# Performance work log

Measured on AMD Instinct MI355X. Metric: run time of the kernel, lower is better.

## Reference

```python
"""Two layers of a hybrid chunk-causal streaming encoder, one inference step for two request groups.

Layer: x += 0.5*SwiGLU1(RMSNorm(x)); x += W_out[concat(diffattn | multiscale pool | short gated conv)](RMSNorm(x)) with one combined
input projection W_in; x += 0.5*SwiGLU2(RMSNorm(x)). Final RMSNorm.

Inputs:
  x_prompt (BATCH, SEQ, D_MODEL), positions 0..SEQ-1, no history
  x_sample (DEC_BATCH, DEC_SEQ, D_MODEL), positions PAST_LEN..PAST_LEN+DEC_SEQ-1
  cache_k, cache_v (DEPTH, DEC_BATCH, PAST_LEN, A_HEADS, 2*A_HEAD_DIM): rotated keys [k1|k2] and values
  state_pool (DEPTH, DEC_BATCH, POOL_HIST, B_WIDTH): last 15 pooling-mixer input rows
  state_conv (DEPTH, DEC_BATCH, CONV_W-1, C_WIDTH): last 2 gated conv input rows
Returns (y_prompt, y_sample, k_prompt, v_prompt, pool_prompt, conv_prompt, k_sample, v_sample, pool_sample, conv_sample):
  y_prompt (BATCH, SEQ, D_MODEL); y_sample (DEC_BATCH, DEC_SEQ, D_MODEL)
  k_prompt, v_prompt (DEPTH, BATCH, SEQ, A_HEADS, 2*A_HEAD_DIM)
  pool_prompt (DEPTH, BATCH, POOL_HIST, B_WIDTH); conv_prompt (DEPTH, BATCH, CONV_W-1, C_WIDTH)
  k_sample, v_sample (DEPTH, DEC_BATCH, DEC_SEQ, A_HEADS, 2*A_HEAD_DIM)
  pool_sample (DEPTH, DEC_BATCH, POOL_HIST, B_WIDTH); conv_sample (DEPTH, DEC_BATCH, CONV_W-1, C_WIDTH)
"""
import math
import jax, jax.numpy as jnp
from jax import lax


D_MODEL = 1024
BATCH = 8
SEQ = 2048
DEPTH = 2
DEC_BATCH = 8
DEC_SEQ = 32
PAST_LEN = 4096

CHUNK = 64
QBLK = 128
D_MIX = D_MODEL
A_WIDTH = D_MIX // 2
A_HEAD_DIM = 64
A_HEADS = A_WIDTH // (2 * A_HEAD_DIM)
A_VDIM = 2 * A_HEAD_DIM
ATTN_SCALE = A_HEAD_DIM ** -0.5
B_WIDTH = D_MIX // 4
POOL_WINDOWS = (2, 4, 8, 16)
N_POOL_GROUPS = len(POOL_WINDOWS)
POOL_GROUP = B_WIDTH // N_POOL_GROUPS
POOL_HIST = max(POOL_WINDOWS) - 1
C_WIDTH = D_MIX // 4
CONV_W = 3
D_FF = 2816
ROPE_THETA = 10000.0
EPS = 1e-6
NEG_INF = -1e30
D_IN = 3 * A_WIDTH + B_WIDTH + 3 * C_WIDTH
SPLITS = [A_WIDTH, 2 * A_WIDTH, 3 * A_WIDTH, 3 * A_WIDTH + B_WIDTH,
          3 * A_WIDTH + B_WIDTH + C_WIDTH, 3 * A_WIDTH + B_WIDTH + 2 * C_WIDTH]


F32 = jnp.float32


def rmsnorm(x, g):
    xf = x.astype(F32)
    y = xf * lax.rsqrt(jnp.mean(xf * xf, axis=-1, keepdims=True) + EPS)
    return (y * g.astype(F32)).astype(x.dtype)


def swiglu(x, wg, wu, wd):
    return (jax.nn.silu(x @ wg) * (x @ wu)) @ wd


def rope(x, pos):
    half = A_HEAD_DIM // 2
    inv = jnp.power(ROPE_THETA, -jnp.arange(half, dtype=F32) / half)
    ang = pos.astype(F32)[:, None] * inv[None, :]
    cos = jnp.cos(ang)[None, :, None, None, :]
    sin = jnp.sin(ang)[None, :, None, None, :]
    xf = x.astype(F32)
    x1, x2 = xf[..., :half], xf[..., half:]
    return jnp.concatenate([x1 * cos - x2 * sin, x2 * cos + x1 * sin], axis=-1).astype(x.dtype)


def diff_attend(q, k, v, mask, lam):
    s = jnp.einsum('bqhcd,bkhcd->bhcqk', q.astype(F32), k) * ATTN_SCALE
    if mask is not None:
        s = jnp.where(mask, s, NEG_INF)
    p = jax.nn.softmax(s, axis=-1)
    a = p[:, :, 0] - lam * p[:, :, 1]
    return jnp.einsum('bhqk,bkhe->bqhe', a, v)


def pool_mix(u_ext, pos, w_pool, scale):
    bsz, tot, _ = u_ext.shape
    t = tot - POOL_HIST
    uf = u_ext.astype(F32)
    cs = jnp.concatenate([jnp.zeros((bsz, 1, B_WIDTH), F32), jnp.cumsum(uf, axis=1)], axis=1)
    cur = uf[:, POOL_HIST:]
    outs = []
    for gi, w in enumerate(POOL_WINDOWS):
        lo, hi = gi * POOL_GROUP, (gi + 1) * POOL_GROUP
        wsum = cs[:, POOL_HIST + 1:, lo:hi] - cs[:, POOL_HIST + 1 - w:POOL_HIST + 1 - w + t, lo:hi]
        cnt = jnp.minimum(pos + 1, w).astype(F32)[None, :, None]
        outs.append(wsum / cnt - cur[..., lo:hi])
    d = jnp.stack(outs, axis=2)
    y = jnp.einsum('btgc,gce->btge', d, w_pool.astype(F32)).reshape(bsz, t, B_WIDTH)
    return (y * scale.astype(F32)).astype(u_ext.dtype)


def short_conv(v_ext, w):
    t = v_ext.shape[1] - (CONV_W - 1)
    y = w[0] * v_ext[:, 0:t]
    for j in range(1, CONV_W):
        y = y + w[j] * v_ext[:, j:j + t]
    return y


def run_trunk(x, pos, cache_k, cache_v, state_pool, state_conv, p):
    bsz, t, _ = x.shape
    new_k, new_v, new_pool, new_conv = [], [], [], []
    for l in range(DEPTH):
        h = rmsnorm(x, p['norm_ffn1'][l])
        x = x + 0.5 * swiglu(h, p['ffn1_gate'][l], p['ffn1_up'][l], p['ffn1_down'][l])
        h = rmsnorm(x, p['norm_mix'][l])
        z = h @ p['w_in'][l]
        q, k, v, u, hc, bg, cg = jnp.split(z, SPLITS, axis=-1)
        q = rope(q.reshape(bsz, t, A_HEADS, 2, A_HEAD_DIM), pos)
        k = rope(k.reshape(bsz, t, A_HEADS, 2, A_HEAD_DIM), pos)
        v = v.reshape(bsz, t, A_HEADS, A_VDIM)
        lam_init = 0.8 - 0.6 * math.exp(-0.3 * l)
        lq1, lk1 = p['lambda_q1'][l].astype(F32), p['lambda_k1'][l].astype(F32)
        lq2, lk2 = p['lambda_q2'][l].astype(F32), p['lambda_k2'][l].astype(F32)
        lam = jnp.exp(jnp.sum(lq1 * lk1)) - jnp.exp(jnp.sum(lq2 * lk2)) + lam_init
        cv = cg * hc
        if cache_k is None:
            kf, vf = k.astype(F32), v.astype(F32)
            nblk = t // QBLK
            qb = q.reshape(bsz, nblk, QBLK, A_HEADS, 2, A_HEAD_DIM).swapaxes(0, 1)
            key_chunk = jnp.arange(t) // CHUNK

            def blk(args):
                qi, bi = args
                q_chunk = (bi * QBLK + jnp.arange(QBLK)) // CHUNK
                mask = key_chunk[None, :] <= q_chunk[:, None]
                return diff_attend(qi, kf, vf, mask, lam)

            o = lax.map(blk, (qb, jnp.arange(nblk)))
            o = o.swapaxes(0, 1).reshape(bsz, t, A_HEADS, A_VDIM)
            pool_ext = jnp.concatenate([jnp.zeros((bsz, POOL_HIST, B_WIDTH), u.dtype), u], axis=1)
            conv_ext = jnp.concatenate([jnp.zeros((bsz, CONV_W - 1, C_WIDTH), cv.dtype), cv], axis=1)
        else:
            past = cache_k.shape[2]
            ck = cache_k[l].reshape(bsz, past, A_HEADS, 2, A_HEAD_DIM)
            k_all = jnp.concatenate([ck.astype(F32), k.astype(F32)], axis=1)
            v_all = jnp.concatenate([cache_v[l].astype(F32), v.astype(F32)], axis=1)
            o = diff_attend(q, k_all, v_all, None, lam)
            pool_ext = jnp.concatenate([state_pool[l].astype(u.dtype), u], axis=1)
            conv_ext = jnp.concatenate([state_conv[l].astype(cv.dtype), cv], axis=1)
        o = rmsnorm(o, p['subln'][l]) * (1.0 - lam_init)
        y_attn = o.reshape(bsz, t, A_WIDTH).astype(x.dtype)
        y_pool = pool_mix(pool_ext, pos, p['pool_w'][l], p['pool_scale'][l])
        y_conv = bg * short_conv(conv_ext, p['conv_w'][l])
        mix = jnp.concatenate([y_attn, y_pool, y_conv], axis=-1) @ p['w_out'][l]
        x = x + mix
        h = rmsnorm(x, p['norm_ffn2'][l])
        x = x + 0.5 * swiglu(h, p['ffn2_gate'][l], p['ffn2_up'][l], p['ffn2_down'][l])
        new_k.append(k.reshape(bsz, t, A_HEADS, 2 * A_HEAD_DIM))
        new_v.append(v)
        new_pool.append(pool_ext[:, -POOL_HIST:])
        new_conv.append(conv_ext[:, -(CONV_W - 1):])
    x = rmsnorm(x, p['final_norm'])
    return x, jnp.stack(new_k), jnp.stack(new_v), jnp.stack(new_pool), jnp.stack(new_conv)


def setup_inputs(seed: int = 0) -> dict:
    key = jax.random.key(seed)
    ks = jax.random.split(key, 32)

    def nrm(k, shape, s):
        return jax.random.normal(k, shape, F32) * s

    def gain(k, shape):
        return 1.0 + 0.1 * jax.random.normal(k, shape, F32)

    return {
        'x_prompt': nrm(ks[0], (BATCH, SEQ, D_MODEL), 1.0),
        'x_sample': nrm(ks[1], (DEC_BATCH, DEC_SEQ, D_MODEL), 1.0),
        'cache_k': nrm(ks[2], (DEPTH, DEC_BATCH, PAST_LEN, A_HEADS, 2 * A_HEAD_DIM), 1.0),
        'cache_v': nrm(ks[3], (DEPTH, DEC_BATCH, PAST_LEN, A_HEADS, A_VDIM), 1.0),
        'state_pool': nrm(ks[4], (DEPTH, DEC_BATCH, POOL_HIST, B_WIDTH), 1.0),
        'state_conv': nrm(ks[5], (DEPTH, DEC_BATCH, CONV_W - 1, C_WIDTH), 1.0),
        'norm_ffn1': gain(ks[6], (DEPTH, D_MODEL)),
        'ffn1_gate': nrm(ks[7], (DEPTH, D_MODEL, D_FF), D_MODEL ** -0.5),
        'ffn1_up': nrm(ks[8], (DEPTH, D_MODEL, D_FF), D_MODEL ** -0.5),
        'ffn1_down': nrm(ks[9], (DEPTH, D_FF, D_MODEL), D_FF ** -0.5),
        'norm_mix': gain(ks[10], (DEPTH, D_MODEL)),
        'w_in': nrm(ks[11], (DEPTH, D_MODEL, D_IN), D_MODEL ** -0.5),
        'lambda_q1': nrm(ks[12], (DEPTH, A_HEAD_DIM), 0.1),
        'lambda_k1': nrm(ks[13], (DEPTH, A_HEAD_DIM), 0.1),
        'lambda_q2': nrm(ks[14], (DEPTH, A_HEAD_DIM), 0.1),
        'lambda_k2': nrm(ks[15], (DEPTH, A_HEAD_DIM), 0.1),
        'subln': gain(ks[16], (DEPTH, A_VDIM)),
        'pool_w': nrm(ks[17], (DEPTH, N_POOL_GROUPS, POOL_GROUP, POOL_GROUP), POOL_GROUP ** -0.5),
        'pool_scale': gain(ks[18], (DEPTH, B_WIDTH)),
        'conv_w': nrm(ks[19], (DEPTH, CONV_W, C_WIDTH), CONV_W ** -0.5),
        'w_out': nrm(ks[20], (DEPTH, D_MIX, D_MODEL), D_MIX ** -0.5),
        'norm_ffn2': gain(ks[21], (DEPTH, D_MODEL)),
        'ffn2_gate': nrm(ks[22], (DEPTH, D_MODEL, D_FF), D_MODEL ** -0.5),
        'ffn2_up': nrm(ks[23], (DEPTH, D_MODEL, D_FF), D_MODEL ** -0.5),
        'ffn2_down': nrm(ks[24], (DEPTH, D_FF, D_MODEL), D_FF ** -0.5),
        'final_norm': gain(ks[25], (D_MODEL,)),
    }


def reference(x_prompt, x_sample, cache_k, cache_v, state_pool, state_conv,
              norm_ffn1, ffn1_gate, ffn1_up, ffn1_down, norm_mix, w_in,
              lambda_q1, lambda_k1, lambda_q2, lambda_k2, subln, pool_w, pool_scale, conv_w,
              w_out, norm_ffn2, ffn2_gate, ffn2_up, ffn2_down, final_norm):
    p = {
        'norm_ffn1': norm_ffn1, 'ffn1_gate': ffn1_gate, 'ffn1_up': ffn1_up, 'ffn1_down': ffn1_down,
        'norm_mix': norm_mix, 'w_in': w_in,
        'lambda_q1': lambda_q1, 'lambda_k1': lambda_k1, 'lambda_q2': lambda_q2, 'lambda_k2': lambda_k2,
        'subln': subln, 'pool_w': pool_w, 'pool_scale': pool_scale, 'conv_w': conv_w, 'w_out': w_out,
        'norm_ffn2': norm_ffn2, 'ffn2_gate': ffn2_gate, 'ffn2_up': ffn2_up, 'ffn2_down': ffn2_down,
        'final_norm': final_norm,
    }
    pos_prompt = jnp.arange(x_prompt.shape[1], dtype=jnp.int32)
    pos_sample = PAST_LEN + jnp.arange(x_sample.shape[1], dtype=jnp.int32)
    y_prompt, k_prompt, v_prompt, pool_prompt, conv_prompt = run_trunk(
        x_prompt, pos_prompt, None, None, None, None, p)
    y_sample, k_sample, v_sample, pool_sample, conv_sample = run_trunk(
        x_sample, pos_sample, cache_k, cache_v, state_pool, state_conv, p)
    return (y_prompt, y_sample, k_prompt, v_prompt, pool_prompt, conv_prompt,
            k_sample, v_sample, pool_sample, conv_sample)
```

## Files before the change

kernel.hip:

```cpp
#include <hip/hip_runtime.h>
#include <hip/hip_cooperative_groups.h>
#include <cstdio>
#include <cstdint>
namespace pg8 {
#define PG8_LAS __attribute__((address_space(3)))
typedef unsigned short bf16_t;
typedef short bf16x8 __attribute__((ext_vector_type(8)));
typedef float f32x4 __attribute__((ext_vector_type(4)));
typedef unsigned u32x4 __attribute__((ext_vector_type(4)));
constexpr int BM = 256, BK = 64, HALF = 128, HTB = HALF * BK * 2  , STAGE_BYTES = 8 * HTB, NXCD = 8, WGM = 8;

__host__ __device__ __forceinline__ int lds_byte(int r, int c) { const int st = (r >> 4) * 2 + (c >> 5), rr = r & 15, cc = c & 31, ob = rr * 64 + cc * 2; return st * 1024 + (ob ^ (((ob >> 9) & 1) << 5)); }
__host__ __device__ __forceinline__ void stage_rc(int b, int& R, int& C) { const int st = b / 1024, sb = b % 1024, swz = sb ^ (((sb >> 9) & 1) << 5); R = (st >> 1) * 16 + swz / 64; C = (st & 1) * 32 + (swz % 64) / 2; }
__host__ __device__ __forceinline__ int perm32(int rho) { const int n = rho >> 4, i = rho & 15; return 8 * (i >> 2) + 4 * n + (i & 3); }

struct Unit { int pm, pn; };
struct Gemm { const bf16_t* A; const bf16_t* Bt; int M, N, K; };

struct StaticOrder {
    int nM, nN, nwg, G, c;
    __host__ __device__ void init(int M, int N, int G_, int c_) { nM = M / BM; nN = N / BM; nwg = nM * nN; G = G_; c = c_; }
    __host__ __device__ bool next(int i, Unit& u) const {
        const long L = (long)i * G + c; if (L >= nwg) return false;
        int wgid = (int)L; { const int q = nwg / NXCD, r = nwg % NXCD, xcd = wgid % NXCD, off = wgid / NXCD; wgid = (xcd < r ? xcd * (q + 1) : r * (q + 1) + (xcd - r) * q) + off; }
        const int nig = WGM * nN, gid = wgid / nig, fm = gid * WGM, gsz = (nM - fm) < WGM ? (nM - fm) : WGM;
        u.pm = fm + ((wgid % nig) % gsz); u.pn = (wgid % nig) / gsz; return true;
    }
    __device__ __forceinline__ void a_ready(const Unit&) const {}
    __device__ __forceinline__ void done(const Unit&) const {}
};

__device__ __forceinline__ unsigned cvt_pk_bf16(float lo, float hi) { unsigned r; asm volatile("v_cvt_pk_bf16_f32 %0, %1, %2" : "=v"(r) : "v"(lo), "v"(hi)); return r; }
typedef float f32x2 __attribute__((ext_vector_type(2)));
typedef unsigned u32x2 __attribute__((ext_vector_type(2)));
constexpr size_t WOFF_ROPE = (size_t)1 << 20, WOFF_QB = (size_t)215 << 20, WOFF_KB = (size_t)232 << 20, WOFF_VB = (size_t)249 << 20, WOFF_ZB = (size_t)266 << 20;
constexpr size_t OOFF_KP = 17039360, OOFF_VP = 33816576, OOFF_PP = 50593792, OOFF_KS = 50663424, OOFF_VS = 50925568, OOFF_PS = 51187712;
__device__ __forceinline__ float silu_mul(float g, float u) { const float e = __builtin_amdgcn_exp2f(-1.4426950408889634f * g); return g * u * __builtin_amdgcn_rcpf(1.0f + e); }
struct EpiSwiGLU {
    static constexpr bool PERM = true, AFTER_DRAIN = false;
    bf16_t* O; int ldc;
    __device__ __forceinline__ void operator()(const f32x4 (&acc)[2][2][4][2], const Unit& u, int wr, int wc, int fr, int fq) const {
        const int row0 = u.pm * BM + wr * 64 + fr; const int col0 = u.pn * 128 + wc * 32 + 8 * fq;
#pragma unroll
        for (int ai = 0; ai < 2; ++ai)
#pragma unroll
            for (int m = 0; m < 4; ++m) {
                bf16_t* p = O + (size_t)(row0 + ai * HALF + m * 16) * ldc + col0;
                const f32x4 g0 = acc[ai][0][m][0], g1 = acc[ai][0][m][1], u0 = acc[ai][1][m][0], u1 = acc[ai][1][m][1];
                u32x4 w;
                w.x = cvt_pk_bf16(silu_mul(g0[0], u0[0]), silu_mul(g0[1], u0[1])); w.y = cvt_pk_bf16(silu_mul(g0[2], u0[2]), silu_mul(g0[3], u0[3]));
                w.z = cvt_pk_bf16(silu_mul(g1[0], u1[0]), silu_mul(g1[1], u1[1])); w.w = cvt_pk_bf16(silu_mul(g1[2], u1[2]), silu_mul(g1[3], u1[3]));
                *(u32x4*)p = w;
                asm volatile("" ::: "memory");
            }
    }
};
struct EpiResid {
    static constexpr bool PERM = false, AFTER_DRAIN = false;
    const float* baseP; const float* baseS; float* out; float scale;
    __device__ __forceinline__ void operator()(const f32x4 (&acc)[2][2][4][2], const Unit& u, int wr, int wc, int fr, int fq) const {
        const int col0 = u.pn * BM + wc * 32 + 4 * fq;
#pragma unroll
        for (int ai = 0; ai < 2; ++ai)
#pragma unroll
            for (int m = 0; m < 4; ++m) {
                const int row = u.pm * BM + ai * HALF + wr * 64 + m * 16 + fr;
                const float* bp = (row < 16384) ? baseP + (size_t)row * 1024 : baseS + (size_t)(row - 16384) * 1024;
                float* op = out + (size_t)row * 1024;
#pragma unroll
                for (int bj = 0; bj < 2; ++bj)
#pragma unroll
                    for (int n = 0; n < 2; ++n) { const int c = col0 + bj * HALF + n * 16; const f32x4 b = *(const f32x4*)(bp + c); *(f32x4*)(op + c) = b + acc[ai][bj][m][n] * scale; }
                asm volatile("" ::: "memory");
            }
    }
};
struct EpiWin {
    static constexpr bool PERM = false, AFTER_DRAIN = false;
    unsigned char* ws; float* outp; int l; float qscale;
    __device__ __forceinline__ void operator()(const f32x4 (&acc)[2][2][4][2], const Unit& u, int wr, int wc, int fr, int fq) const {
        const int pn = u.pn;
        bf16_t* const Qb = (bf16_t*)(ws + WOFF_QB); bf16_t* const Kb = (bf16_t*)(ws + WOFF_KB); bf16_t* const Vb = (bf16_t*)(ws + WOFF_VB); bf16_t* const Zb = (bf16_t*)(ws + WOFF_ZB);
        const float* const rope = (const float*)(ws + WOFF_ROPE);
        float* const kP = outp + OOFF_KP + (size_t)l * 16384 * 512; float* const vP = outp + OOFF_VP + (size_t)l * 16384 * 512;
        float* const kS = outp + OOFF_KS + (size_t)l * 256 * 512; float* const vS = outp + OOFF_VS + (size_t)l * 256 * 512;
        float* const poolP = outp + OOFF_PP + (size_t)l * 8 * 15 * 256; float* const poolS = outp + OOFF_PS + (size_t)l * 8 * 15 * 256;
#pragma unroll
        for (int ai = 0; ai < 2; ++ai)
#pragma unroll
            for (int m = 0; m < 4; ++m) {
                const int row = u.pm * BM + ai * HALF + wr * 64 + m * 16 + fr;
                const bool smp = row >= 16384; const int rs = row - 16384;
                const int prow = smp ? 2048 + (rs & 31) : (row & 2047);
#pragma unroll
                for (int bj = 0; bj < 2; ++bj) {
                    const int dlo = 16 * (wc & 1) + 4 * fq, lc0 = 64 * (2 * bj + (wc >> 1)) + dlo;
                    const f32x4 a0 = acc[ai][bj][m][0], a1 = acc[ai][bj][m][1];
                    if (pn < 4) {
                        const f32x4 cs = *(const f32x4*)(rope + (size_t)prow * 64 + dlo), sn = *(const f32x4*)(rope + (size_t)prow * 64 + 32 + dlo);
                        const f32x4 r0 = a0 * cs - a1 * sn, r1 = a1 * cs + a0 * sn;
                        if (pn < 2) {
                            const int col = 256 * pn + lc0; bf16_t* q = Qb + (size_t)row * 512 + col;
                            u32x2 w0, w1; w0.x = cvt_pk_bf16(r0[0] * qscale, r0[1] * qscale); w0.y = cvt_pk_bf16(r0[2] * qscale, r0[3] * qscale);
                            w1.x = cvt_pk_bf16(r1[0] * qscale, r1[1] * qscale); w1.y = cvt_pk_bf16(r1[2] * qscale, r1[3] * qscale);
                            *(u32x2*)q = w0; *(u32x2*)(q + 32) = w1;
                        } else {
                            const int col = 256 * (pn - 2) + lc0; bf16_t* k = Kb + (size_t)row * 512 + col;
                            float* ko = smp ? kS + (size_t)rs * 512 + col : kP + (size_t)row * 512 + col;
                            *(f32x4*)ko = r0; *(f32x4*)(ko + 32) = r1;
// ... 351 lines not shown
    #pragma unroll
    for(int i=0;i<4;++i){const int row=i*8+(lane>>3),ch=lane&7; const u32x4 v=*(const u32x4*)(stg+row*64+ch*8); ATTN_STORE16(Ow+(long)row*PO+ch*8,v);} }
  asm volatile("s_waitcnt lgkmcnt(0)\n\ts_barrier":::"memory");
  #undef DMA_K
  #undef DMA_V
  #undef CMASK
  #undef START
  #undef RESC
  #undef ROT
}
#undef SBAR
#undef WAIT_BAR
}
namespace cg = cooperative_groups;
#define LAS __attribute__((address_space(3)))
typedef unsigned short bf16;
typedef unsigned v4u __attribute__((ext_vector_type(4)));
typedef unsigned v2u __attribute__((ext_vector_type(2)));
typedef float f32x4 __attribute__((ext_vector_type(4)));
typedef float f32x2 __attribute__((ext_vector_type(2)));
typedef float f32x16 __attribute__((ext_vector_type(16)));
typedef short bf16x8 __attribute__((ext_vector_type(8)));

constexpr int NWAVES = 8;
constexpr int D = 1024, MP = 16384, MS = 256, M = MP + MS, FF = 2816, DIN = 2560;
constexpr float EPS = 1e-6f;
constexpr float C2 = 0.125f * 1.4426950408889634f;
constexpr size_t OFF_Y = 0, OFF_KP = 17039360, OFF_VP = 33816576, OFF_PP = 50593792, OFF_CP = 50655232, OFF_KS = 50663424, OFF_VS = 50925568, OFF_PS = 51187712, OFF_CS = 51249152, OUT_TOTAL = 51257344;
constexpr size_t MiB = 1u << 20;
constexpr size_t WS_ROPE = 1 * MiB, WS_POOLWT = 2 * MiB, WS_W = 4 * MiB, WL = 40 * MiB;
constexpr size_t W_GU1 = 0, W_D1 = 11 * MiB, W_IN = 16 * MiB + MiB / 2, W_OUT = 21 * MiB + MiB / 2, W_GU2 = 23 * MiB + MiB / 2, W_D2 = 34 * MiB + MiB / 2;
constexpr size_t WS_X = 84 * MiB, WS_H = 149 * MiB, WS_MIX = 182 * MiB, WS_ACT = 215 * MiB;
constexpr size_t WS_QB = 215 * MiB, WS_KB = 232 * MiB, WS_VB = 249 * MiB, WS_ZB = 266 * MiB;
constexpr size_t WS_OB = 305 * MiB, WS_OPART = 338 * MiB, WS_ML = 347 * MiB, WS_END = 348 * MiB;
static_assert(WS_ROPE == pg8::WOFF_ROPE && WS_QB == pg8::WOFF_QB && WS_KB == pg8::WOFF_KB && WS_VB == pg8::WOFF_VB && WS_ZB == pg8::WOFF_ZB && OFF_KP == pg8::OOFF_KP && OFF_VP == pg8::OOFF_VP && OFF_PP == pg8::OOFF_PP && OFF_KS == pg8::OOFF_KS && OFF_VS == pg8::OOFF_VS && OFF_PS == pg8::OOFF_PS, "offsets");
static_assert(WS_ACT + (size_t)M * FF * 2 <= WS_OB && WS_ZB + (size_t)M * 1024 * 2 <= WS_OB && WS_X + (size_t)M * D * 4 <= WS_H && WS_H + (size_t)M * D * 2 <= WS_MIX && WS_MIX + (size_t)M * D * 2 <= WS_ACT, "ws map");
static_assert(WS_OB + (size_t)M * 1024 * 2 <= WS_OPART && WS_OPART + (size_t)32 * 2 * 9 * 32 * 128 * 4 <= WS_ML && WS_ML + (size_t)32 * 2 * 9 * 32 * 2 * 4 <= WS_END, "ws map 2");
constexpr int LDS_BYTES = 147456;

__device__ __forceinline__ unsigned pk2(float lo, float hi) { f32x2 v = {lo, hi}; typedef __bf16 b2 __attribute__((ext_vector_type(2))); b2 b = __builtin_convertvector(v, b2); return __builtin_bit_cast(unsigned, b); }
__device__ __forceinline__ float bf2f(unsigned short b) { return __builtin_bit_cast(float, (unsigned)b << 16); }
__device__ __forceinline__ bf16x8 pack8(f32x4 a, f32x4 b) { v4u w; w.x = pk2(a.x, a.y); w.y = pk2(a.z, a.w); w.z = pk2(b.x, b.y); w.w = pk2(b.z, b.w); return __builtin_bit_cast(bf16x8, w); }
__device__ __forceinline__ int crow(int r, int hi) { return (r & 3) + 8 * (r >> 2) + 4 * hi; }
__device__ __forceinline__ void xhalf_pair(float m, float& a, float& b) { a = m; b = m; asm volatile("s_nop 1\n\tv_permlane32_swap_b32 %0, %1\n\ts_nop 1" : "+v"(a), "+v"(b)); }
__device__ __forceinline__ float xhalf_max(float m) { float a, b; xhalf_pair(m, a, b); return fmaxf(a, b); }
__device__ __forceinline__ float xhalf_sum(float m) { float a, b; xhalf_pair(m, a, b); return a + b; }
template <int O> __device__ __forceinline__ float swz_xor(float v) { return __builtin_bit_cast(float, __builtin_amdgcn_ds_swizzle(__builtin_bit_cast(int, v), (O << 10) | 0x1f)); }
__device__ __forceinline__ float wave_sum(float v) {
    v += swz_xor<1>(v); v += swz_xor<2>(v); v += swz_xor<4>(v); v += swz_xor<8>(v); v += swz_xor<16>(v);
    return xhalf_sum(v);
}
#define LDS_WAIT() asm volatile("s_waitcnt lgkmcnt(0)" ::: "memory")

struct Params { const float* in[26]; float* out; unsigned char* ws; };
typedef const __attribute__((address_space(4))) unsigned char* karg_ptr;
__device__ __forceinline__ karg_ptr kargs() { karg_ptr k = (karg_ptr)__builtin_amdgcn_kernarg_segment_ptr(); asm volatile("" : "+s"(k)); return k; }
__device__ __forceinline__ const float* KIN(int i) { return *(const float* const __attribute__((address_space(4)))*)(kargs() + 8 * i); }
__device__ __forceinline__ float* KOUT() { return *(float* const __attribute__((address_space(4)))*)(kargs() + 8 * 26); }
__device__ __forceinline__ unsigned char* KWS() { return *(unsigned char* const __attribute__((address_space(4)))*)(kargs() + 8 * 27); }

template <int MODE> __device__ __forceinline__ int wmap(int nl, int row_off) {
    if (MODE == 0) return row_off + nl;
    if (MODE == 1) return (nl >> 7) * 256 + (nl & 127) + row_off;
    const int u = nl >> 8, lc = nl & 255, A = lc >> 6, n = (lc >> 5) & 1, B = (lc >> 4) & 1, f = lc & 15;
    return u * 256 + 128 * (A >> 1) + 32 * (2 * (A & 1) + B) + 16 * n + f;
}
template <int MODE> __device__ __forceinline__ void transpose_item(const float* W, int K, int N, bf16* WT, int row_off, LAS float* scr, int item, int lane) {
    const int nblk = N / 32, kb = item / nblk, nb = item % nblk, k0 = 64 * kb, n0 = 32 * nb;
#pragma unroll 8
    for (int i = 0; i < 32; ++i) { const int kk = 2 * i + (lane >> 5); scr[kk * 33 + (lane & 31)] = W[(size_t)(k0 + kk) * N + n0 + (lane & 31)]; }
    LDS_WAIT(); asm volatile("" ::: "memory");
// ... 29 lines not shown
    }
    bf16* pwt_ = (bf16*)(KWS() + WS_POOLWT);
    for (int i = gw * 64 + lane; i < 2 * 4 * 64 * 64; i += NGW * 64) {
        const int c = i & 63, e = (i >> 6) & 63, lg = i >> 12;
        pwt_[i] = (bf16)(pk2(KIN(17)[(size_t)lg * 4096 + c * 64 + e], 0.f) & 0xffffu);
    }
}
template <bool FINAL> __device__ __forceinline__ void norm_rows(const float* srcP, const float* srcS, const float* g, bf16* H, float* outf, int gw, int NGW, int lane) {
    const f32x4* g4 = (const f32x4*)g + lane;
    f32x4 gv[4];
#pragma unroll
    for (int j = 0; j < 4; ++j) gv[j] = g4[64 * j];
    for (int m = gw; m < M; m += NGW) {
        const float* xr = (m < MP) ? srcP + (size_t)m * D : srcS + (size_t)(m - MP) * D;
        const f32x4* x4 = (const f32x4*)xr + lane;
        f32x4 v[4]; float s = 0.f;
#pragma unroll
        for (int j = 0; j < 4; ++j) { v[j] = x4[64 * j]; s += (v[j].x * v[j].x + v[j].y * v[j].y) + (v[j].z * v[j].z + v[j].w * v[j].w); }
        const float rstd = 1.0f / sqrtf(wave_sum(s) * (1.0f / D) + EPS);
        if (FINAL) {
            f32x4* o4 = (f32x4*)(outf + (size_t)m * D) + lane;
#pragma unroll
            for (int j = 0; j < 4; ++j) o4[64 * j] = v[j] * rstd * gv[j];
        } else {
            v2u* o2 = (v2u*)(H + (size_t)m * D) + lane;
#pragma unroll
            for (int j = 0; j < 4; ++j) { const f32x4 y = v[j] * rstd * gv[j]; v2u w; w.x = pk2(y.x, y.y); w.y = pk2(y.z, y.w); o2[64 * j] = w; }
        }
    }
}
__device__ __forceinline__ f32x16 mfma32(bf16x8 a, bf16x8 b, f32x16 c) { return __builtin_amdgcn_mfma_f32_32x32x16_bf16(a, b, c, 0, 0, 0); }


__device__ __forceinline__ void skinny_gemm(LAS unsigned char* lds, const bf16* A, const bf16* Bt, int K, const float* base, float* out, float scale, int vcu, int G, int tid) {
    const int lane = tid & 63, r32 = lane & 31, hi = lane >> 5, wid = __builtin_amdgcn_readfirstlane(tid >> 6);
    LAS float* R = (LAS float*)lds;
    for (int tile = vcu; tile < 256; tile += G) {
        const int rt = tile >> 5, ct = tile & 31, kw = K >> 3, k0 = wid * kw;
        const bf16* ap = A + (size_t)(rt * 32 + r32) * K + k0 + hi * 8; const bf16* bp = Bt + (size_t)(ct * 32 + r32) * K + k0 + hi * 8;
        f32x16 acc;
#pragma unroll
        for (int r = 0; r < 16; ++r) acc[r] = 0.f;
#pragma unroll 4
        for (int ks = 0; ks < kw; ks += 16) { const bf16x8 a = *(const bf16x8*)(ap + ks), b = *(const bf16x8*)(bp + ks); acc = mfma32(a, b, acc); }
#pragma unroll
        for (int r = 0; r < 16; ++r) R[(wid * 32 + crow(r, hi)) * 32 + r32] = acc[r];
        __syncthreads();
        { const int e = tid * 2, row = e >> 5, col = e & 31; f32x2 s = {0.f, 0.f};
#pragma unroll
          for (int w = 0; w < 8; ++w) s += *(const LAS f32x2*)(R + (w * 32 + row) * 32 + col);
          const size_t o = (size_t)(rt * 32 + row) * 1024 + ct * 32 + col; const f32x2 bv = *(const f32x2*)(base + o); *(f32x2*)(out + o) = bv + s * scale; }
        __syncthreads();
    }
}

__device__ __forceinline__ void sample_piece(LAS unsigned char* lds, int pc, int l, const bf16* Qb, const float* cache_k, const float* cache_v, const float* knew, const float* vnew, float* OPART, float* MLP, int tid) {
    const int lane = tid & 63, r32 = lane & 31, hi = lane >> 5, wid = __builtin_amdgcn_readfirstlane(tid >> 6);
    const int b = pc >> 5, h = (pc >> 3) & 3, s = pc & 7;
    const bf16* qrow = Qb + (size_t)(MP + b * 32 + r32) * 512 + h * 128 + hi * 8;
    LAS float* ML = (LAS float*)lds;
    LAS float* FAC = (LAS float*)(lds + 4096);
    LAS float* OX = (LAS float*)(lds + 8192);
    const int nrounds = (s == 7) ? 2 : 1;
    for (int rd = 0; rd < nrounds; ++rd) {
        const float *Kt, *Vt; int nvalid;
        if (rd == 0) { const size_t off = ((size_t)((l * 8 + b) * 4096 + (s * 8 + wid) * 64)) * 512 + h * 128; Kt = cache_k + off; Vt = cache_v + off; nvalid = 64; }
        else { const size_t off = ((size_t)(l * 8 + b) * 32) * 512 + h * 128; Kt = knew + off; Vt = vnew + off; nvalid = (wid == 0) ? 32 : 0; }
        float mrow[2], lrow[2]; bf16x8 pw[2][4];
#pragma unroll
        for (int c = 0; c < 2; ++c) { mrow[c] = -1e30f; lrow[c] = 0.f;
#pragma unroll
            for (int k = 0; k < 4; ++k) pw[c][k] = (bf16x8){0, 0, 0, 0, 0, 0, 0, 0}; }
        if (nvalid > 0) {
#pragma unroll
            for (int c = 0; c < 2; ++c) {
                bf16x8 qf[4];
#pragma unroll
                for (int d0 = 0; d0 < 4; ++d0) qf[d0] = *(const bf16x8*)(qrow + c * 64 + d0 * 16);
                f32x16 sc[2];
#pragma unroll
                for (int kvb = 0; kvb < 2; ++kvb) {
                    if (kvb * 32 < nvalid) {
                        f32x16 a;
#pragma unroll
// ... 342 lines not shown
    if (threadIdx.x == 0) {
        __builtin_amdgcn_s_waitcnt(0);
        unsigned nloc = st[0], nx = st[1];
        if (nloc == 0u) { xcd_barrier_complete(bar, x, nloc, nx); st[0] = nloc; st[1] = nx; }
        const unsigned old = xb_add(&bar[XB_XSUB(x)], 1u);
        const unsigned gen = old / nloc;
        if (old + 1u == (gen + 1u) * nloc) {
            __builtin_amdgcn_fence(__ATOMIC_RELEASE, "agent");
            asm volatile("s_waitcnt vmcnt(0)" ::: "memory");
            const unsigned og = xb_add(&bar[XB_TOP], 1u);
            const unsigned tg = og / nx;
            if (og + 1u == (tg + 1u) * nx) xb_add(&bar[XB_TOPGEN], 1u);
            else XB_SPIN(xb_ld(&bar[XB_TOPGEN]) == tg, bar);
            __builtin_amdgcn_fence(__ATOMIC_ACQUIRE, "agent");
            xb_add(&bar[XB_XGEN(x)], 1u);
            asm volatile("s_waitcnt vmcnt(0)" ::: "memory");
        } else {
            XB_SPIN(xb_ld(&bar[XB_XGEN(x)]) == gen, bar);
            __builtin_amdgcn_fence(__ATOMIC_ACQUIRE, "agent");
            asm volatile("s_waitcnt vmcnt(0)" ::: "memory");
        }
    }
    __syncthreads();
}
#define CG_SYNC() do { asm volatile("s_waitcnt vmcnt(0) lgkmcnt(0)" ::: "memory"); grid.sync(); asm volatile("" ::: "memory"); } while (0)
#define GRID_SYNC() xcd_barrier((unsigned*)KWS() + 4096, xcc, (volatile LAS unsigned*)(lds + LDS_BYTES - 64))
__global__ void __launch_bounds__(NWAVES * 64, 2) mega_fwd(Params p) {
    extern __shared__ __attribute__((aligned(16))) unsigned char lds_raw[];
    LAS unsigned char* lds = (LAS unsigned char*)lds_raw;
    cg::grid_group grid = cg::this_grid();
    const int tid = threadIdx.x, lane = tid & 63, wave = __builtin_amdgcn_readfirstlane(tid >> 6);
    const int G = gridDim.x; const int bx = blockIdx.x; const int vcu0 = (G % 8 == 0) ? (bx % 8) * (G / 8) + bx / 8 : bx;
    const int NGW = G * NWAVES;
#define X ((float*)(ws + WS_X))
#define H ((bf16*)(ws + WS_H))
#define MIX ((bf16*)(ws + WS_MIX))
#define ACT ((bf16*)(ws + WS_ACT))
#define Qb ((bf16*)(ws + WS_QB))
#define Kb ((bf16*)(ws + WS_KB))
#define Vb ((bf16*)(ws + WS_VB))
#define Zb ((bf16*)(ws + WS_ZB))
#define Ob ((bf16*)(ws + WS_OB))
#define OPART ((float*)(ws + WS_OPART))
#define MLP ((float*)(ws + WS_ML))
#define pwt ((const bf16*)(ws + WS_POOLWT))
    if (tid < 16) ((LAS unsigned*)(lds + LDS_BYTES - 64))[tid] = 0u;
    const unsigned xcc = xb_xcc_id();
    if (tid == 0) (void)xb_add((unsigned*)KWS() + 4096 + XB_XCNT(xcc), 1u);
    __syncthreads();
    { const int gw = vcu0 * NWAVES + wave; prologue(lds, gw, NGW, wave, lane); }
    CG_SYNC();
#define FRESH_IDS() int tid = threadIdx.x; asm volatile("" : "+v"(tid)); const int lane = tid & 63, wave = __builtin_amdgcn_readfirstlane(tid >> 6); int vcu = vcu0; asm volatile("" : "+s"(vcu)); const int gw = vcu * NWAVES + wave; (void)lane; (void)gw; (void)wave
#pragma unroll 1
    for (int step = 0; step < 4; ++step) {
        const int l = step >> 1, f = step & 1;
        const bool first = (step == 0);
        { FRESH_IDS(); unsigned char* const ws = KWS();
          norm_rows<false>(first ? KIN(0) : X, first ? KIN(1) : X + (size_t)MP * D, (f ? KIN(21) : KIN(6)) + l * D, H, nullptr, gw, NGW, lane); }
        GRID_SYNC();
        { FRESH_IDS(); unsigned char* const ws = KWS(); unsigned char* const wl = ws + WS_W + (size_t)l * WL;
          pg8::Gemm g{H, (const bf16*)(wl + (f ? W_GU2 : W_GU1)), M, 2 * FF, D}; pg8::StaticOrder S; S.init(M, 2 * FF, G, bx);
          pg8::EpiSwiGLU E{ACT, FF};
          pg8::gemm_phase<pg8::EpiSwiGLU, pg8::StaticOrder, true, true>(lds, g, S, E); }
        GRID_SYNC();
        { FRESH_IDS(); unsigned char* const ws = KWS(); unsigned char* const wl = ws + WS_W + (size_t)l * WL;
          pg8::Gemm g{ACT, (const bf16*)(wl + (f ? W_D2 : W_D1)), MP, D, FF}; pg8::StaticOrder S; S.init(MP, D, G, bx);
          pg8::EpiResid E{first ? KIN(0) : X, first ? KIN(1) : X + (size_t)MP * D, X, 0.5f};
          pg8::gemm_phase<pg8::EpiResid, pg8::StaticOrder, true, true>(lds, g, S, E);
          skinny_gemm(lds, ACT + (size_t)MP * FF, (const bf16*)(wl + (f ? W_D2 : W_D1)), FF, first ? KIN(1) : X + (size_t)MP * D, X + (size_t)MP * D, 0.5f, vcu, G, tid); }
        GRID_SYNC();
        if (f == 0) {
            { FRESH_IDS(); unsigned char* const ws = KWS();
              norm_rows<false>(X, X + (size_t)MP * D, KIN(10) + l * D, H, nullptr, gw, NGW, lane); }
            GRID_SYNC();
            { FRESH_IDS(); unsigned char* const ws = KWS(); unsigned char* const wl = ws + WS_W + (size_t)l * WL;
              pg8::Gemm g{H, (const bf16*)(wl + W_IN), M, DIN, D}; pg8::StaticOrder S; S.init(M, DIN, G, bx);
              pg8::EpiWin E{ws, KOUT(), l, C2};
              pg8::gemm_phase<pg8::EpiWin, pg8::StaticOrder, true, true>(lds, g, S, E); }
            GRID_SYNC();
#if !PROBE_SLOW_ATTN
            { FRESH_IDS(); unsigned char* const ws = KWS();
              for (int i = 0; i < 4; ++i) {
                const int L = i * G + vcu; if (L >= 1024) break;
                const int bh = (L & 255) >> 1, sI = L & 1, ii = L >> 8;
                const int qb = sI == 0 ? (ii == 0 ? 7 : ii == 1 ? 0 : ii == 2 ? 4 : 3) : (ii == 0 ? 6 : ii == 1 ? 1 : ii == 2 ? 5 : 2);
                const int b = bh >> 4, vh = bh & 15, hh = vh >> 2, c = (vh >> 1) & 1, hf = vh & 1;
                attn_body::attn_unit<8>(b, qb, (const attn_body::bf16*)(Qb + (hh * 2 + c) * 64), (const attn_body::bf16*)(Kb + (hh * 2 + c) * 64), (const attn_body::bf16*)(Vb + hh * 128 + hf * 64),
                                        (attn_body::bf16*)(Ob + c * 512 + hh * 128 + hf * 64), (char*)lds_raw);
              } }
            __syncthreads();
            { FRESH_IDS(); unsigned char* const ws = KWS(); float* const outp = KOUT();
              for (int pc = vcu; pc < 256; pc += G)
                sample_piece(lds, pc, l, Qb, KIN(2), KIN(3), outp + OFF_KS, outp + OFF_VS, OPART, MLP, tid); }
            __syncthreads();
#endif
            { FRESH_IDS(); unsigned char* const ws = KWS(); float* const outp = KOUT();
              for (int tl = vcu; tl < 264; tl += G)
                poolconv_tile(lds, tl, l, Zb, MIX, KIN(4), KIN(5), pwt, KIN(18), KIN(19), outp + OFF_CP, outp + OFF_CS, tid); }
            GRID_SYNC();
#if PROBE_SLOW_PC
            { FRESH_IDS(); unsigned char* const ws = KWS();
              slow_pc_phase(l, Zb, MIX, gw, NGW, lane); }
#endif
#if PROBE_SLOW_ATTN
            { FRESH_IDS(); unsigned char* const ws = KWS();
              slow_attn_phase(l, Qb, KOUT(), KIN(2), KIN(3), MIX, gw, NGW, lane); }
#else
            { FRESH_IDS(); unsigned char* const ws = KWS();
              combine_phase(l, Ob, OPART, MLP, MIX, gw, NGW, lane); }
#endif
            GRID_SYNC();
            { FRESH_IDS(); unsigned char* const ws = KWS(); unsigned char* const wl = ws + WS_W + (size_t)l * WL;
              pg8::Gemm g{MIX, (const bf16*)(wl + W_OUT), MP, D, D}; pg8::StaticOrder S; S.init(MP, D, G, bx);
              pg8::EpiResid E{X, X + (size_t)MP * D, X, 1.0f};
              pg8::gemm_phase<pg8::EpiResid, pg8::StaticOrder, true, true>(lds, g, S, E);
              skinny_gemm(lds, MIX + (size_t)MP * D, (const bf16*)(wl + W_OUT), D, X + (size_t)MP * D, X + (size_t)MP * D, 1.0f, vcu, G, tid); }
            GRID_SYNC();
        }
    }
    { FRESH_IDS(); unsigned char* const ws = KWS();
      norm_rows<true>(X, X + (size_t)MP * D, KIN(25), nullptr, KOUT() + OFF_Y, gw, NGW, lane); }
}

extern "C" void kernel_launch(void* const* d_in, const int* in_sizes, int n_in, void* d_out, int out_size, void* d_ws, size_t ws_size, hipStream_t stream) {
    static int grid = 0;
    if (grid == 0) {
        if (n_in != 26 || (size_t)out_size != OUT_TOTAL || ws_size < WS_END) { fprintf(stderr, "kernel_launch: unexpected problem shape: n_in %d out %d ws %zu\n", n_in, out_size, ws_size); grid = -1; return; }
        int dev = 0, cus = 0, per_cu = 0;
        if (hipGetDevice(&dev) != hipSuccess || hipDeviceGetAttribute(&cus, hipDeviceAttributeMultiprocessorCount, dev) != hipSuccess) { grid = -1; return; }
        if (hipFuncSetAttribute((const void*)mega_fwd, hipFuncAttributeMaxDynamicSharedMemorySize, LDS_BYTES) != hipSuccess) { fprintf(stderr, "kernel_launch: hipFuncSetAttribute failed\n"); grid = -1; return; }
        if (hipOccupancyMaxActiveBlocksPerMultiprocessor(&per_cu, (const void*)mega_fwd, NWAVES * 64, LDS_BYTES) != hipSuccess || per_cu < 1) { fprintf(stderr, "kernel_launch: occupancy query says %d\n", per_cu); per_cu = 1; }
        (void)hipGetLastError();
        grid = cus * per_cu;
    }
    if (grid < 0) return;
    if (hipMemsetAsync(d_ws, 0, 65536, stream) != hipSuccess) { fprintf(stderr, "kernel_launch: memset failed\n"); return; }
    Params p{};
    for (int i = 0; i < 26; ++i) p.in[i] = (const float*)d_in[i];
    p.out = (float*)d_out; p.ws = (unsigned char*)d_ws;
    void* args[] = {&p};
    const hipError_t e = hipLaunchCooperativeKernel((const void*)mega_fwd, dim3(grid), dim3(NWAVES * 64), args, LDS_BYTES, stream);
    if (e != hipSuccess) fprintf(stderr, "kernel_launch: cooperative launch failed: %s (grid %d)\n", hipGetErrorString(e), grid);
}
```

Baseline: 2.086 ms.

## Fuse RMSNorm into residual GEMM epilogues via cross-tile row-sum exchange

Removes the standalone norm_rows phases and their grid syncs by having the residual GEMM epilogues compute per-row sums of squares. Each epilogue publishes its partial sums to global slots and spins on a per-row-block counter until all column tiles for its rows are done, then writes the normalized bf16 activations (or the final fp32 output). The residual stream X is also switched from fp32 to bf16, which halves its traffic but lowers the precision of accumulation across layers. The cost is spin-waiting between tiles that share rows, which depends on all four column tiles of a row block being resident together to avoid stalls or deadlock-like timeouts.

```diff
diff --git a/kernel.hip b/kernel.hip
--- a/kernel.hip
+++ b/kernel.hip
@@ -19,8 +19,8 @@
 
 struct StaticOrder {
     int nM, nN, nwg, G, c;
-    __host__ __device__ void init(int M, int N, int G_, int c_) { nM = M / BM; nN = N / BM; nwg = nM * nN; G = G_; c = c_; }
-    __host__ __device__ bool next(int i, Unit& u) const {
+    __host__ __device__ __forceinline__ void init(int M, int N, int G_, int c_) { nM = M / BM; nN = N / BM; nwg = nM * nN; G = G_; c = c_; }
+    __host__ __device__ __forceinline__ bool next(int i, Unit& u) const {
         const long L = (long)i * G + c; if (L >= nwg) return false;
         int wgid = (int)L; { const int q = nwg / NXCD, r = nwg % NXCD, xcd = wgid % NXCD, off = wgid / NXCD; wgid = (xcd < r ? xcd * (q + 1) : r * (q + 1) + (xcd - r) * q) + off; }
         const int nig = WGM * nN, gid = wgid / nig, fm = gid * WGM, gsz = (nM - fm) < WGM ? (nM - fm) : WGM;
@@ -75,6 +75,75 @@
             }
     }
 };
+constexpr float RMS_EPS = 1e-6f;
+__device__ __forceinline__ float rstd_of(float ss) { return 1.0f / sqrtf(ss * (1.0f / 1024.0f) + RMS_EPS); }
+
+#define PG8_RLX_AGENT __ATOMIC_RELAXED, __HIP_MEMORY_SCOPE_AGENT
+template <bool BASE16> struct EpiResidNorm {
+    static constexpr bool PERM = false, AFTER_DRAIN = true;
+    const void* baseP; bf16_t* out; float scale; bf16_t* hb; float* yout; const float* gain; unsigned* slots; unsigned* cnt;
+    __device__ __forceinline__ void fused(f32x4 (&acc)[2][2][4][2], const Unit& u, int wr, int wc, int fr, int fq, PG8_LAS unsigned char* lds, int wid, int lane) const {
+        PG8_LAS float* P = (PG8_LAS float*)lds;
+        PG8_LAS float* S = (PG8_LAS float*)(lds + 4096);
+        const int col0 = u.pn * BM + wc * 32 + 4 * fq;
+#pragma unroll
+        for (int ai = 0; ai < 2; ++ai)
+#pragma unroll
+            for (int m = 0; m < 4; ++m) {
+                const int rl = ai * HALF + wr * 64 + m * 16 + fr; const size_t ro = (size_t)(u.pm * BM + rl) * 1024;
+                float ss = 0.f;
+#pragma unroll
+                for (int bj = 0; bj < 2; ++bj)
+#pragma unroll
+                    for (int n = 0; n < 2; ++n) { const int c = col0 + bj * HALF + n * 16; f32x4 bv;
+                        if (BASE16) { const u32x2 bw = *(const u32x2*)((const bf16_t*)baseP + ro + c); bv[0] = __builtin_bit_cast(float, bw.x << 16); bv[1] = __builtin_bit_cast(float, bw.x & 0xffff0000u); bv[2] = __builtin_bit_cast(float, bw.y << 16); bv[3] = __builtin_bit_cast(float, bw.y & 0xffff0000u); }
+                        else bv = *(const f32x4*)((const float*)baseP + ro + c);
+                        const f32x4 v = bv + acc[ai][bj][m][n] * scale; acc[ai][bj][m][n] = v;
+                        if (out) { u32x2 w; w.x = cvt_pk_bf16(v[0], v[1]); w.y = cvt_pk_bf16(v[2], v[3]); *(u32x2*)(out + ro + c) = w; }
+                        ss += (v[0] * v[0] + v[1] * v[1]) + (v[2] * v[2] + v[3] * v[3]); }
+                ss += __builtin_bit_cast(float, __builtin_amdgcn_ds_swizzle(__builtin_bit_cast(int, ss), (16 << 10) | 0x1f));
+                { float a = ss, b2 = ss; asm volatile("s_nop 1\n\tv_permlane32_swap_b32 %0, %1\n\ts_nop 1" : "+v"(a), "+v"(b2)); ss = a + b2; }
+                if (fq == 0) P[rl * 4 + wc] = ss;
+                if (m & 1) asm volatile("" ::: "memory");
+            }
+        asm volatile("s_waitcnt lgkmcnt(0)\n\ts_barrier" ::: "memory");
+        const int t = wid * 64 + lane;
+        if (t < 256) { const float s = (P[t * 4] + P[t * 4 + 1]) + (P[t * 4 + 2] + P[t * 4 + 3]);
+            __hip_atomic_store(slots + (size_t)(u.pm * BM + t) * 4 + u.pn, __builtin_bit_cast(unsigned, s), PG8_RLX_AGENT); }
+        asm volatile("s_waitcnt vmcnt(0)" ::: "memory");
+        if (wid < 4 && lane == 0) __hip_atomic_fetch_add(cnt, 1u, PG8_RLX_AGENT);
+        if (wid == 0) {
+            unsigned spins = 0;
+            while ((unsigned)__builtin_amdgcn_readfirstlane(__hip_atomic_load(cnt, PG8_RLX_AGENT)) < 16u) { __builtin_amdgcn_s_sleep(2); if (++spins > (1u << 22)) break; }
+            __builtin_amdgcn_fence(__ATOMIC_ACQUIRE, "agent");
+        }
+        asm volatile("s_waitcnt vmcnt(0) lgkmcnt(0)\n\ts_barrier" ::: "memory");
+        if (t < 256) { const unsigned* sl = slots + (size_t)(u.pm * BM + t) * 4; float tot = 0.f;
+#pragma unroll
+            for (int k = 0; k < 4; ++k) tot += __builtin_bit_cast(float, __hip_atomic_load(sl + k, PG8_RLX_AGENT));
+            S[t] = rstd_of(tot); }
+        asm volatile("s_waitcnt lgkmcnt(0)\n\ts_barrier" ::: "memory");
+        f32x4 g4[2][2];
+#pragma unroll
+        for (int bj = 0; bj < 2; ++bj)
+#pragma unroll
+            for (int n = 0; n < 2; ++n) g4[bj][n] = *(const f32x4*)(gain + col0 + bj * HALF + n * 16);
+#pragma unroll
+        for (int ai = 0; ai < 2; ++ai)
+#pragma unroll
+            for (int m = 0; m < 4; ++m) {
+                const int rl = ai * HALF + wr * 64 + m * 16 + fr; const size_t ro = (size_t)(u.pm * BM + rl) * 1024; const float r = S[rl];
+#pragma unroll
+                for (int bj = 0; bj < 2; ++bj)
+#pragma unroll
+                    for (int n = 0; n < 2; ++n) { const int c = col0 + bj * HALF + n * 16; const f32x4 y = acc[ai][bj][m][n] * r * g4[bj][n];
+                        if (hb) { u32x2 w; w.x = cvt_pk_bf16(y[0], y[1]); w.y = cvt_pk_bf16(y[2], y[3]); *(u32x2*)(hb + ro + c) = w; }
+                        else *(f32x4*)(yout + ro + c) = y; }
+            }
+        asm volatile("s_waitcnt lgkmcnt(0)\n\ts_barrier" ::: "memory");
+    }
+};
+
 struct EpiWin {
     static constexpr bool PERM = false, AFTER_DRAIN = false;
     unsigned char* ws; float* outp; int l; float qscale;
@@ -492,11 +561,13 @@
 constexpr size_t W_GU1 = 0, W_D1 = 11 * MiB, W_IN = 16 * MiB + MiB / 2, W_OUT = 21 * MiB + MiB / 2, W_GU2 = 23 * MiB + MiB / 2, W_D2 = 34 * MiB + MiB / 2;
 constexpr size_t WS_X = 84 * MiB, WS_H = 149 * MiB, WS_MIX = 182 * MiB, WS_ACT = 215 * MiB;
 constexpr size_t WS_QB = 215 * MiB, WS_KB = 232 * MiB, WS_VB = 249 * MiB, WS_ZB = 266 * MiB;
-constexpr size_t WS_OB = 305 * MiB, WS_OPART = 338 * MiB, WS_ML = 347 * MiB, WS_END = 348 * MiB;
+constexpr size_t WS_OB = 305 * MiB, WS_OPART = 338 * MiB, WS_ML = 347 * MiB, WS_END = 352 * MiB;
 static_assert(WS_ROPE == pg8::WOFF_ROPE && WS_QB == pg8::WOFF_QB && WS_KB == pg8::WOFF_KB && WS_VB == pg8::WOFF_VB && WS_ZB == pg8::WOFF_ZB && OFF_KP == pg8::OOFF_KP && OFF_VP == pg8::OOFF_VP && OFF_PP == pg8::OOFF_PP && OFF_KS == pg8::OOFF_KS && OFF_VS == pg8::OOFF_VS && OFF_PS == pg8::OOFF_PS, "offsets");
 static_assert(WS_ACT + (size_t)M * FF * 2 <= WS_OB && WS_ZB + (size_t)M * 1024 * 2 <= WS_OB && WS_X + (size_t)M * D * 4 <= WS_H && WS_H + (size_t)M * D * 2 <= WS_MIX && WS_MIX + (size_t)M * D * 2 <= WS_ACT, "ws map");
 static_assert(WS_OB + (size_t)M * 1024 * 2 <= WS_OPART && WS_OPART + (size_t)32 * 2 * 9 * 32 * 128 * 4 <= WS_ML && WS_ML + (size_t)32 * 2 * 9 * 32 * 2 * 4 <= WS_END, "ws map 2");
 constexpr int LDS_BYTES = 147456;
+constexpr size_t CTL_BYTES = 262144, CTL_CNT = 65536;
+constexpr size_t WS_SLOTP = 350 * MiB, WS_SLOTS = 351 * MiB;
 
 __device__ __forceinline__ unsigned pk2(float lo, float hi) { f32x2 v = {lo, hi}; typedef __bf16 b2 __attribute__((ext_vector_type(2))); b2 b = __builtin_convertvector(v, b2); return __builtin_bit_cast(unsigned, b); }
 __device__ __forceinline__ float bf2f(unsigned short b) { return __builtin_bit_cast(float, (unsigned)b << 16); }
@@ -592,9 +663,11 @@
 __device__ __forceinline__ f32x16 mfma32(bf16x8 a, bf16x8 b, f32x16 c) { return __builtin_amdgcn_mfma_f32_32x32x16_bf16(a, b, c, 0, 0, 0); }
 
 
-__device__ __forceinline__ void skinny_gemm(LAS unsigned char* lds, const bf16* A, const bf16* Bt, int K, const float* base, float* out, float scale, int vcu, int G, int tid) {
+template <bool BASE16> __device__ __forceinline__ void skinny_gemm(LAS unsigned char* lds, const bf16* A, const bf16* Bt, int K, const void* base, bf16* out, float scale, bf16* hb, float* yout, const float* gain,
+                                            unsigned* slots, unsigned* cnt8, int vcu, int G, int tid) {
     const int lane = tid & 63, r32 = lane & 31, hi = lane >> 5, wid = __builtin_amdgcn_readfirstlane(tid >> 6);
     LAS float* R = (LAS float*)lds;
+    __syncthreads();
     for (int tile = vcu; tile < 256; tile += G) {
         const int rt = tile >> 5, ct = tile & 31, kw = K >> 3, k0 = wid * kw;
         const bf16* ap = A + (size_t)(rt * 32 + r32) * K + k0 + hi * 8; const bf16* bp = Bt + (size_t)(ct * 32 + r32) * K + k0 + hi * 8;
@@ -606,10 +679,30 @@
 #pragma unroll
         for (int r = 0; r < 16; ++r) R[(wid * 32 + crow(r, hi)) * 32 + r32] = acc[r];
         __syncthreads();
-        { const int e = tid * 2, row = e >> 5, col = e & 31; f32x2 s = {0.f, 0.f};
-#pragma unroll
-          for (int w = 0; w < 8; ++w) s += *(const LAS f32x2*)(R + (w * 32 + row) * 32 + col);
-          const size_t o = (size_t)(rt * 32 + row) * 1024 + ct * 32 + col; const f32x2 bv = *(const f32x2*)(base + o); *(f32x2*)(out + o) = bv + s * scale; }
+        const int e = tid * 2, row = e >> 5, col = e & 31; f32x2 s = {0.f, 0.f};
+#pragma unroll
+        for (int w = 0; w < 8; ++w) s += *(const LAS f32x2*)(R + (w * 32 + row) * 32 + col);
+        const size_t o = (size_t)(rt * 32 + row) * 1024 + ct * 32 + col; f32x2 bv; if (BASE16) { const unsigned bw = *(const unsigned*)((const bf16*)base + o); bv.x = bf2f(bw & 0xffff); bv.y = bf2f(bw >> 16); } else bv = *(const f32x2*)((const float*)base + o);
+        const f32x2 v = bv + s * scale;
+        if (out) *(unsigned*)(out + o) = pk2(v.x, v.y);
+        float ss = v.x * v.x + v.y * v.y; ss += swz_xor<1>(ss); ss += swz_xor<2>(ss); ss += swz_xor<4>(ss); ss += swz_xor<8>(ss);
+        if ((tid & 15) == 0) __hip_atomic_store(slots + (size_t)(rt * 32 + row) * 32 + ct, __builtin_bit_cast(unsigned, ss), __ATOMIC_RELAXED, __HIP_MEMORY_SCOPE_AGENT);
+        asm volatile("s_waitcnt vmcnt(0)" ::: "memory");
+        __syncthreads();
+        if (tid == 0) {
+            __hip_atomic_fetch_add(cnt8 + 64 * rt, 1u, __ATOMIC_RELAXED, __HIP_MEMORY_SCOPE_AGENT);
+            unsigned spins = 0;
+            while (__hip_atomic_load(cnt8 + 64 * rt, __ATOMIC_RELAXED, __HIP_MEMORY_SCOPE_AGENT) < 32u) { __builtin_amdgcn_s_sleep(2); if (++spins > (1u << 22)) break; }
+            __builtin_amdgcn_fence(__ATOMIC_ACQUIRE, "agent");
+            asm volatile("s_waitcnt vmcnt(0)" ::: "memory");
+        }
+        __syncthreads();
+        { const unsigned* sl = slots + (size_t)(rt * 32 + row) * 32 + (tid & 15) * 2;
+          float tot = __builtin_bit_cast(float, __hip_atomic_load(sl, __ATOMIC_RELAXED, __HIP_MEMORY_SCOPE_AGENT)) + __builtin_bit_cast(float, __hip_atomic_load(sl + 1, __ATOMIC_RELAXED, __HIP_MEMORY_SCOPE_AGENT));
+          tot += swz_xor<1>(tot); tot += swz_xor<2>(tot); tot += swz_xor<4>(tot); tot += swz_xor<8>(tot);
+          const float r = 1.0f / sqrtf(tot * (1.0f / 1024.0f) + EPS);
+          const f32x2 gv = *(const f32x2*)(gain + ct * 32 + col); const f32x2 y = v * r * gv;
+          if (hb) *(unsigned*)(hb + o) = pk2(y.x, y.y); else *(f32x2*)(yout + o) = y; }
         __syncthreads();
     }
 }
@@ -1018,7 +1111,7 @@
     const int tid = threadIdx.x, lane = tid & 63, wave = __builtin_amdgcn_readfirstlane(tid >> 6);
     const int G = gridDim.x; const int bx = blockIdx.x; const int vcu0 = (G % 8 == 0) ? (bx % 8) * (G / 8) + bx / 8 : bx;
     const int NGW = G * NWAVES;
-#define X ((float*)(ws + WS_X))
+#define X ((bf16*)(ws + WS_X))
 #define H ((bf16*)(ws + WS_H))
 #define MIX ((bf16*)(ws + WS_MIX))
 #define ACT ((bf16*)(ws + WS_ACT))
@@ -1034,37 +1127,42 @@
     const unsigned xcc = xb_xcc_id();
     if (tid == 0) (void)xb_add((unsigned*)KWS() + 4096 + XB_XCNT(xcc), 1u);
     __syncthreads();
-    { const int gw = vcu0 * NWAVES + wave; prologue(lds, gw, NGW, wave, lane); }
+    { const int gw = vcu0 * NWAVES + wave; prologue(lds, gw, NGW, wave, lane);
+      norm_rows<false>(KIN(0), KIN(1), KIN(6), (bf16*)(KWS() + WS_H), nullptr, gw, NGW, lane); }
     CG_SYNC();
 #define FRESH_IDS() int tid = threadIdx.x; asm volatile("" : "+v"(tid)); const int lane = tid & 63, wave = __builtin_amdgcn_readfirstlane(tid >> 6); int vcu = vcu0; asm volatile("" : "+s"(vcu)); const int gw = vcu * NWAVES + wave; (void)lane; (void)gw; (void)wave
+#define CNT(nid, idx) ((unsigned*)(ws + CTL_CNT) + (size_t)((nid) * 80 + (idx)) * 64)
 #pragma unroll 1
     for (int step = 0; step < 4; ++step) {
         const int l = step >> 1, f = step & 1;
         const bool first = (step == 0);
-        { FRESH_IDS(); unsigned char* const ws = KWS();
-          norm_rows<false>(first ? KIN(0) : X, first ? KIN(1) : X + (size_t)MP * D, (f ? KIN(21) : KIN(6)) + l * D, H, nullptr, gw, NGW, lane); }
-        GRID_SYNC();
         { FRESH_IDS(); unsigned char* const ws = KWS(); unsigned char* const wl = ws + WS_W + (size_t)l * WL;
           pg8::Gemm g{H, (const bf16*)(wl + (f ? W_GU2 : W_GU1)), M, 2 * FF, D}; pg8::StaticOrder S; S.init(M, 2 * FF, G, bx);
           pg8::EpiSwiGLU E{ACT, FF};
           pg8::gemm_phase<pg8::EpiSwiGLU, pg8::StaticOrder, true, true>(lds, g, S, E); }
         GRID_SYNC();
         { FRESH_IDS(); unsigned char* const ws = KWS(); unsigned char* const wl = ws + WS_W + (size_t)l * WL;
+          const bool last = (step == 3);
+          const float* const gn = last ? KIN(25) : (f ? KIN(6) + (l + 1) * D : KIN(10) + l * D);
+          const int nid = step * 2;
+          float* const yo = KOUT() + OFF_Y;
           pg8::Gemm g{ACT, (const bf16*)(wl + (f ? W_D2 : W_D1)), MP, D, FF}; pg8::StaticOrder S; S.init(MP, D, G, bx);
-          pg8::EpiResid E{first ? KIN(0) : X, first ? KIN(1) : X + (size_t)MP * D, X, 0.5f};
-          pg8::gemm_phase<pg8::EpiResid, pg8::StaticOrder, true, true>(lds, g, S, E);
-          skinny_gemm(lds, ACT + (size_t)MP * FF, (const bf16*)(wl + (f ? W_D2 : W_D1)), FF, first ? KIN(1) : X + (size_t)MP * D, X + (size_t)MP * D, 0.5f, vcu, G, tid); }
+          { pg8::Unit u0; const int pm0 = S.next(0, u0) ? u0.pm : 0;
+            if (first) { pg8::EpiResidNorm<false> E{KIN(0), X, 0.5f, H, yo, gn, (unsigned*)(ws + WS_SLOTP), CNT(nid, pm0)};
+                         pg8::gemm_phase<pg8::EpiResidNorm<false>, pg8::StaticOrder, false, true>(lds, g, S, E); }
+            else { pg8::EpiResidNorm<true> E{X, last ? nullptr : X, 0.5f, last ? nullptr : H, yo, gn, (unsigned*)(ws + WS_SLOTP), CNT(nid, pm0)};
+                   pg8::gemm_phase<pg8::EpiResidNorm<true>, pg8::StaticOrder, false, true>(lds, g, S, E); } }
+          if (first) skinny_gemm<false>(lds, ACT + (size_t)MP * FF, (const bf16*)(wl + W_D1), FF, KIN(1), X + (size_t)MP * D, 0.5f, H + (size_t)MP * D, yo + (size_t)MP * D, gn, (unsigned*)(ws + WS_SLOTS), CNT(nid, 64), vcu, G, tid);
+          else skinny_gemm<true>(lds, ACT + (size_t)MP * FF, (const bf16*)(wl + (f ? W_D2 : W_D1)), FF, X + (size_t)MP * D, last ? nullptr : X + (size_t)MP * D, 0.5f,
+                      last ? nullptr : H + (size_t)MP * D, yo + (size_t)MP * D, gn, (unsigned*)(ws + WS_SLOTS), CNT(nid, 64), vcu, G, tid); }
+        if (step == 3) break;
         GRID_SYNC();
         if (f == 0) {
-            { FRESH_IDS(); unsigned char* const ws = KWS();
-              norm_rows<false>(X, X + (size_t)MP * D, KIN(10) + l * D, H, nullptr, gw, NGW, lane); }
-            GRID_SYNC();
             { FRESH_IDS(); unsigned char* const ws = KWS(); unsigned char* const wl = ws + WS_W + (size_t)l * WL;
               pg8::Gemm g{H, (const bf16*)(wl + W_IN), M, DIN, D}; pg8::StaticOrder S; S.init(M, DIN, G, bx);
               pg8::EpiWin E{ws, KOUT(), l, C2};
               pg8::gemm_phase<pg8::EpiWin, pg8::StaticOrder, true, true>(lds, g, S, E); }
             GRID_SYNC();
-#if !PROBE_SLOW_ATTN
             { FRESH_IDS(); unsigned char* const ws = KWS();
               for (int i = 0; i < 4; ++i) {
                 const int L = i * G + vcu; if (L >= 1024) break;
@@ -1079,33 +1177,24 @@
               for (int pc = vcu; pc < 256; pc += G)
                 sample_piece(lds, pc, l, Qb, KIN(2), KIN(3), outp + OFF_KS, outp + OFF_VS, OPART, MLP, tid); }
             __syncthreads();
-#endif
             { FRESH_IDS(); unsigned char* const ws = KWS(); float* const outp = KOUT();
               for (int tl = vcu; tl < 264; tl += G)
                 poolconv_tile(lds, tl, l, Zb, MIX, KIN(4), KIN(5), pwt, KIN(18), KIN(19), outp + OFF_CP, outp + OFF_CS, tid); }
             GRID_SYNC();
-#if PROBE_SLOW_PC
-            { FRESH_IDS(); unsigned char* const ws = KWS();
-              slow_pc_phase(l, Zb, MIX, gw, NGW, lane); }
-#endif
-#if PROBE_SLOW_ATTN
-            { FRESH_IDS(); unsigned char* const ws = KWS();
-              slow_attn_phase(l, Qb, KOUT(), KIN(2), KIN(3), MIX, gw, NGW, lane); }
-#else
             { FRESH_IDS(); unsigned char* const ws = KWS();
               combine_phase(l, Ob, OPART, MLP, MIX, gw, NGW, lane); }
-#endif
             GRID_SYNC();
             { FRESH_IDS(); unsigned char* const ws = KWS(); unsigned char* const wl = ws + WS_W + (size_t)l * WL;
+              const float* const gn = KIN(21) + l * D; const int nid = step * 2 + 1;
               pg8::Gemm g{MIX, (const bf16*)(wl + W_OUT), MP, D, D}; pg8::StaticOrder S; S.init(MP, D, G, bx);
-              pg8::EpiResid E{X, X + (size_t)MP * D, X, 1.0f};
-              pg8::gemm_phase<pg8::EpiResid, pg8::StaticOrder, true, true>(lds, g, S, E);
-              skinny_gemm(lds, MIX + (size_t)MP * D, (const bf16*)(wl + W_OUT), D, X + (size_t)MP * D, X + (size_t)MP * D, 1.0f, vcu, G, tid); }
+              { pg8::Unit u0; const int pm0 = S.next(0, u0) ? u0.pm : 0;
+                pg8::EpiResidNorm<true> E{X, X, 1.0f, H, nullptr, gn, (unsigned*)(ws + WS_SLOTP), CNT(nid, pm0)};
+                pg8::gemm_phase<pg8::EpiResidNorm<true>, pg8::StaticOrder, false, true>(lds, g, S, E); }
+              skinny_gemm<true>(lds, MIX + (size_t)MP * D, (const bf16*)(wl + W_OUT), D, X + (size_t)MP * D, X + (size_t)MP * D, 1.0f, H + (size_t)MP * D, nullptr, gn,
+                          (unsigned*)(ws + WS_SLOTS), CNT(nid, 64), vcu, G, tid); }
             GRID_SYNC();
         }
     }
-    { FRESH_IDS(); unsigned char* const ws = KWS();
-      norm_rows<true>(X, X + (size_t)MP * D, KIN(25), nullptr, KOUT() + OFF_Y, gw, NGW, lane); }
 }
 
 extern "C" void kernel_launch(void* const* d_in, const int* in_sizes, int n_in, void* d_out, int out_size, void* d_ws, size_t ws_size, hipStream_t stream) {
@@ -1120,7 +1209,7 @@
         grid = cus * per_cu;
     }
     if (grid < 0) return;
-    if (hipMemsetAsync(d_ws, 0, 65536, stream) != hipSuccess) { fprintf(stderr, "kernel_launch: memset failed\n"); return; }
+    if (hipMemsetAsync(d_ws, 0, CTL_BYTES, stream) != hipSuccess) { fprintf(stderr, "kernel_launch: memset failed\n"); return; }
     Params p{};
     for (int i = 0; i < 26; ++i) p.in[i] = (const float*)d_in[i];
     p.out = (float*)d_out; p.ws = (unsigned char*)d_ws;
```

New measurement: 2.020 ms. -3.1%, faster.
